# Kernel optimization log

Hardware: AMD Instinct MI355X
Metric: run time of the kernel (lower is better)

The kernel has to match this reference:

```python
"""One hybrid streaming-encoder layer with parallel head groups (Hymba-style).

Inputs:  x (BATCH, SEQ, D_MODEL) float32 residual stream,
         c (BATCH, D_MODEL) float32 per-sequence conditioning vector,
         positions (BATCH, SEQ) int32 absolute stream positions (used by rotary),
         plus all learned parameters (stacked with a leading DEPTH axis).
Output:  (BATCH, SEQ, D_MODEL).

Per layer:
  adaLN(c) -> shift/scale/gate for the mixer and channel sub-layers
  mixer:   h = RMSNorm(x)*(1+scale)+shift; one combined input projection whose columns
           are split between (A) multi-head latent attention (low-rank q / kv latents,
           decoupled rotary key, QK-norm, chunk-causal dense attention) and (B) chunked
           attention over a 9-chunk key band with clipped relative-position bias and
           QK-norm; head-group outputs concatenated -> one output projection -> gated residual
  channel: h = RMSNorm(x)*(1+scale)+shift; gated MLP with causal depthwise conv (width 3)
           between up-projection and SiLU gate -> gated residual
"""
import jax, jax.numpy as jnp
from jax import lax

D_MODEL = 1024
BATCH = 16
SEQ = 2048
DEPTH = 1

CHUNK = 64
LEFT_CHUNKS = 8
BAND = (LEFT_CHUNKS + 1) * CHUNK
Q_BLOCK = 128
MLA_HEADS = 8
MLA_Q_RANK = 256
MLA_KV_RANK = 128
MLA_NOPE = 64
MLA_ROPE = 32
MLA_QK = MLA_NOPE + MLA_ROPE
MLA_V = 64
ROPE_THETA = 10000.0
CA_HEADS = 8
CA_HEAD_DIM = 64
REL_CLIP = 128
D_MIX = MLA_HEADS * MLA_V + CA_HEADS * CA_HEAD_DIM
D_IN = MLA_Q_RANK + MLA_KV_RANK + MLA_ROPE + 3 * CA_HEADS * CA_HEAD_DIM
D_FF = 2816
CONV_WIDTH = 3
N_MOD = 6
EPS = 1e-6
NEG_INF = -1e30


def rmsnorm(x, g):
    xf = x.astype(jnp.float32)
    y = xf * lax.rsqrt(jnp.mean(xf * xf, axis=-1, keepdims=True) + EPS)
    return (y * g.astype(jnp.float32)).astype(x.dtype)


def modulate(h, shift, scale):
    return h * (1 + scale[:, None, :]) + shift[:, None, :]


def rope(x, positions):
    half = x.shape[-1] // 2
    inv = jnp.power(ROPE_THETA, -jnp.arange(half, dtype=jnp.float32) / half)
    ang = positions.astype(jnp.float32)[..., None] * inv
    cos = jnp.cos(ang)[:, :, None, :]
    sin = jnp.sin(ang)[:, :, None, :]
    xf = x.astype(jnp.float32)
    x1, x2 = xf[..., :half], xf[..., half:]
    out = jnp.concatenate([x1 * cos - x2 * sin, x2 * cos + x1 * sin], axis=-1)
    return out.astype(x.dtype)


def mla_attention(q, k, v):
    B, S, H, Dq = q.shape
    nqb = S // Q_BLOCK
    scale = Dq ** -0.5
    key_chunk = jnp.arange(S) // CHUNK
    qb = q.reshape(B, nqb, Q_BLOCK, H, Dq).swapaxes(0, 1)

    def block(args):
        qi, i = args
        s = jnp.einsum('bqhd,bkhd->bhqk', qi, k,
                       preferred_element_type=jnp.float32) * scale
        q_chunk = (i * Q_BLOCK + jnp.arange(Q_BLOCK)) // CHUNK
        mask = key_chunk[None, :] <= q_chunk[:, None]
        s = jnp.where(mask[None, None], s, NEG_INF)
        p = jax.nn.softmax(s, axis=-1).astype(v.dtype)
        return jnp.einsum('bhqk,bkhd->bqhd', p, v)

    o = lax.map(block, (qb, jnp.arange(nqb)))
    return o.swapaxes(0, 1).reshape(B, S, H * v.shape[-1])


def chunk_attention(q, k, v, rel_bias):
    B, S, H, D = q.shape
    nc = S // CHUNK
    pad = LEFT_CHUNKS * CHUNK
    scale = D ** -0.5
    k_pad = jnp.pad(k, ((0, 0), (pad, 0), (0, 0), (0, 0)))
    v_pad = jnp.pad(v, ((0, 0), (pad, 0), (0, 0), (0, 0)))
    qi = jnp.arange(CHUNK)
    kj = jnp.arange(BAND)
    rel = (pad + qi[:, None]) - kj[None, :]
    bias = rel_bias[:, jnp.clip(rel, -REL_CLIP, REL_CLIP) + REL_CLIP].astype(jnp.float32)
    qc = q.reshape(B, nc, CHUNK, H, D).swapaxes(0, 1)

    def one_chunk(args):
        qch, ci = args
        kb = lax.dynamic_slice_in_dim(k_pad, ci * CHUNK, BAND, axis=1)
        vb = lax.dynamic_slice_in_dim(v_pad, ci * CHUNK, BAND, axis=1)
        s = jnp.einsum('bqhd,bkhd->bhqk', qch, kb,
                       preferred_element_type=jnp.float32) * scale + bias[None]
        valid = kj >= (LEFT_CHUNKS - ci) * CHUNK
        s = jnp.where(valid[None, None, None, :], s, NEG_INF)
        p = jax.nn.softmax(s, axis=-1).astype(vb.dtype)
        return jnp.einsum('bhqk,bkhd->bqhd', p, vb)

    o = lax.map(one_chunk, (qc, jnp.arange(nc)))
    return o.swapaxes(0, 1).reshape(B, S, H * D)


def causal_dwconv(u, w, b):
    S = u.shape[1]
    up = jnp.pad(u, ((0, 0), (CONV_WIDTH - 1, 0), (0, 0)))
    out = up[:, 0:S] * w[0]
    for j in range(1, CONV_WIDTH):
        out = out + up[:, j:j + S] * w[j]
    return out + b


def setup_inputs(seed: int = 0) -> dict:
    key = jax.random.key(seed)
    ks = jax.random.split(key, 24)
    f32 = jnp.float32

    def nrm(k, shape, fan_in):
        return jax.random.normal(k, shape, f32) * (fan_in ** -0.5)

    def gain(k, shape):
        return 1.0 + 0.05 * jax.random.normal(k, shape, f32)

    L = DEPTH
    x = jax.random.normal(ks[0], (BATCH, SEQ, D_MODEL), f32)
    c = jax.random.normal(ks[1], (BATCH, D_MODEL), f32)
    offsets = jax.random.randint(ks[2], (BATCH, 1), 0, 4096, dtype=jnp.int32)
    positions = (offsets + jnp.arange(SEQ, dtype=jnp.int32)[None, :]).astype(jnp.int32)
    return {
        "x": x,
        "c": c,
        "positions": positions,
        "w_ada": nrm(ks[3], (L, D_MODEL, N_MOD * D_MODEL), D_MODEL),
        "b_ada": 0.02 * jax.random.normal(ks[4], (L, N_MOD * D_MODEL), f32),
        "g_attn_norm": gain(ks[5], (L, D_MODEL)),
        "w_in": nrm(ks[6], (L, D_MODEL, D_IN), D_MODEL),
        "g_q_latent": gain(ks[7], (L, MLA_Q_RANK)),
        "g_kv_latent": gain(ks[8], (L, MLA_KV_RANK)),
        "w_q_up": nrm(ks[9], (L, MLA_Q_RANK, MLA_HEADS * MLA_QK), MLA_Q_RANK),
        "w_kv_up": nrm(ks[10], (L, MLA_KV_RANK, MLA_HEADS * (MLA_NOPE + MLA_V)), MLA_KV_RANK),
        "g_mla_q": gain(ks[11], (L, MLA_QK)),
        "g_mla_k": gain(ks[12], (L, MLA_QK)),
        "g_ca_q": gain(ks[13], (L, CA_HEAD_DIM)),
        "g_ca_k": gain(ks[14], (L, CA_HEAD_DIM)),
        "rel_bias": 0.5 * jax.random.normal(ks[15], (L, CA_HEADS, 2 * REL_CLIP + 1), f32),
        "w_out": nrm(ks[16], (L, D_MIX, D_MODEL), D_MIX),
        "g_mlp_norm": gain(ks[17], (L, D_MODEL)),
        "w_up": nrm(ks[18], (L, D_MODEL, 2 * D_FF), D_MODEL),
        "conv_w": nrm(ks[19], (L, CONV_WIDTH, 2 * D_FF), CONV_WIDTH),
        "conv_b": 0.02 * jax.random.normal(ks[20], (L, 2 * D_FF), f32),
        "w_down": nrm(ks[21], (L, D_FF, D_MODEL), D_FF),
    }


def reference(x, c, positions, w_ada, b_ada, g_attn_norm, w_in, g_q_latent, g_kv_latent,
              w_q_up, w_kv_up, g_mla_q, g_mla_k, g_ca_q, g_ca_k, rel_bias, w_out,
              g_mlp_norm, w_up, conv_w, conv_b, w_down):
    B, S, _ = x.shape
    split_pts = [MLA_Q_RANK, MLA_Q_RANK + MLA_KV_RANK, MLA_Q_RANK + MLA_KV_RANK + MLA_ROPE]
    for l in range(DEPTH):
        mod = jnp.dot(jax.nn.silu(c), w_ada[l]) + b_ada[l]
        sh_a, sc_a, g_a, sh_m, sc_m, g_m = jnp.split(mod, N_MOD, axis=-1)

        h = modulate(rmsnorm(x, g_attn_norm[l]), sh_a, sc_a)
        proj = jnp.dot(h, w_in[l])
        q_lat, kv_lat, k_rope, ca_qkv = jnp.split(proj, split_pts, axis=-1)

        q = jnp.dot(rmsnorm(q_lat, g_q_latent[l]), w_q_up[l]).reshape(B, S, MLA_HEADS, MLA_QK)
        kv = jnp.dot(rmsnorm(kv_lat, g_kv_latent[l]), w_kv_up[l]).reshape(B, S, MLA_HEADS, MLA_NOPE + MLA_V)
        k_nope, v = kv[..., :MLA_NOPE], kv[..., MLA_NOPE:]
        k = jnp.concatenate(
            [k_nope, jnp.broadcast_to(k_rope[:, :, None, :], (B, S, MLA_HEADS, MLA_ROPE))], axis=-1)
        q = rmsnorm(q, g_mla_q[l])
        k = rmsnorm(k, g_mla_k[l])
        q = jnp.concatenate([q[..., :MLA_NOPE], rope(q[..., MLA_NOPE:], positions)], axis=-1)
        k = jnp.concatenate([k[..., :MLA_NOPE], rope(k[..., MLA_NOPE:], positions)], axis=-1)
        o_mla = mla_attention(q, k, v)

        ca = ca_qkv.reshape(B, S, 3, CA_HEADS, CA_HEAD_DIM)
        cq = rmsnorm(ca[:, :, 0], g_ca_q[l])
        ck = rmsnorm(ca[:, :, 1], g_ca_k[l])
        cv = ca[:, :, 2]
        o_ca = chunk_attention(cq, ck, cv, rel_bias[l])

        mixed = jnp.dot(jnp.concatenate([o_mla, o_ca], axis=-1), w_out[l])
        x = x + g_a[:, None, :] * mixed

        h = modulate(rmsnorm(x, g_mlp_norm[l]), sh_m, sc_m)
        u = causal_dwconv(jnp.dot(h, w_up[l]), conv_w[l], conv_b[l])
        gate, val = jnp.split(u, 2, axis=-1)
        x = x + g_m[:, None, :] * jnp.dot(jax.nn.silu(gate) * val, w_down[l])
    return x
```

## Files before the change

kernel.hip:

```cpp
#include <hip/hip_runtime.h>
#include <cstdio>
#include <cstdint>

#define LAS __attribute__((address_space(3)))
#define GAS __attribute__((address_space(1)))
typedef unsigned short bf16_t;
typedef short bf16x8 __attribute__((ext_vector_type(8)));
typedef short s16x4 __attribute__((ext_vector_type(4)));
typedef float f32x2 __attribute__((ext_vector_type(2)));
typedef float f32x4 __attribute__((ext_vector_type(4)));
typedef float f32x16 __attribute__((ext_vector_type(16)));
typedef unsigned u32x2 __attribute__((ext_vector_type(2)));
typedef unsigned u32x4 __attribute__((ext_vector_type(4)));
typedef __bf16 bf16x2_t __attribute__((ext_vector_type(2)));

#ifndef MK_N_LAUNCHES
#define MK_N_LAUNCHES 1
#endif

constexpr int BATCH = 16, SEQ = 2048, DM = 1024, MTOK = BATCH * SEQ;
constexpr int NMOD = 6 * DM;
constexpr int DFF = 2816, DFF2 = 5632;
constexpr float EPS = 1e-6f;
constexpr float LOG2E = 1.4426950408889634f;
// ... 332 lines not shown
                    asm volatile("" ::: "memory");
                }
        } else {
            const int bj0 = wc - 2, h0 = 2 * u.pn + bj0;
            const f32x4 g0 = *(const f32x4*)(g + 64 + 4 * fq), g1 = *(const f32x4*)(g + 80 + 4 * fq);
#pragma unroll
            for (int ai = 0; ai < 2; ++ai)
#pragma unroll
                for (int m = 0; m < 4; ++m) {
                    const size_t row = row0 + ai * 128 + m * 16;
#pragma unroll
                    for (int bj = 0; bj < 2; ++bj) *(u32x4*)(VM + row * 512 + (2 * u.pn + bj) * 64 + 32 * (wc - 2) + 8 * fq) = pack8(acc[ai][bj][m][0], acc[ai][bj][m][1]);
                    const f32x2 t = *(const LAS f32x2*)(red + (ai * 128 + m * 16 + rl0) * 8 + 2 * bj0);
                    const float rk = rsqrtf((t[0] + t[1] + SSR[row]) * (1.0f / 96.0f) + EPS);
                    const f32x4 cs = *(const f32x4*)(cosT + row * 16 + 4 * fq), sn = *(const f32x4*)(sinT + row * 16 + 4 * fq);
                    const f32x4 x1 = *(const f32x4*)(KR + row * 32 + 4 * fq) * rk * g0, x2 = *(const f32x4*)(KR + row * 32 + 16 + 4 * fq) * rk * g1;
                    bf16_t* hp = KM + row * 768 + h0 * 96;
                    *(u32x2*)(hp + 64 + 4 * fq) = pack4(x1 * cs - x2 * sn); *(u32x2*)(hp + 80 + 4 * fq) = pack4(x2 * cs + x1 * sn);
                    asm volatile("" ::: "memory");
                }
        }
    }
};

struct EpiQKV {
    static constexpr bool APERM = false;
    EpiQ q; EpiKV kv;
    __device__ __forceinline__ void operator()(const f32x4 (&acc)[2][2][4][2], const Unit& u, int wr, int wc, int fr, int fq, LAS float* red) const {
        if (u.pn < 4) q(acc, u, wr, wc, fr, fq, red);
        else { Unit v; v.pm = u.pm; v.pn = u.pn - 4; kv(acc, v, wr, wc, fr, fq, red); }
    }
};

struct EpiRes {
    static constexpr bool APERM = false;
    const float* base; float* out; const float* gate;
    __device__ __forceinline__ void operator()(const f32x4 (&acc)[2][2][4][2], const Unit& u, int wr, int wc, int fr, int fq, LAS float* red) const {
        asm volatile("" : "+v"(fr), "+v"(fq), "+s"(wr), "+s"(wc));
        const int b = u.pm >> 3; const int col0 = u.pn * 256 + wc * 32 + 8 * fq;
        f32x4 gv[2][2];
#pragma unroll
        for (int bj = 0; bj < 2; ++bj)
#pragma unroll
            for (int n = 0; n < 2; ++n) gv[bj][n] = *(const f32x4*)(gate + (size_t)b * NMOD + col0 + 128 * bj + 4 * n);
#pragma unroll
        for (int ai = 0; ai < 2; ++ai)
#pragma unroll
            for (int m = 0; m < 4; ++m) {
                const size_t off = ((size_t)u.pm * 256 + ai * 128 + wr * 64 + m * 16 + fr) * DM + col0;
#pragma unroll
                for (int bj = 0; bj < 2; ++bj)
#pragma unroll
                    for (int n = 0; n < 2; ++n) { const f32x4 xs = *(const f32x4*)(base + off + 128 * bj + 4 * n); *(f32x4*)(out + off + 128 * bj + 4 * n) = xs + gv[bj][n] * acc[ai][bj][m][n]; }
                if (m & 1) asm volatile("" ::: "memory");
            }
    }
};

__device__ __forceinline__ float dpp_shr1(float v) { return __builtin_bit_cast(float, __builtin_amdgcn_update_dpp(0, __builtin_bit_cast(int, v), 0x111, 0xF, 0xF, false)); }
__device__ __forceinline__ f32x4 dpp_shr1(f32x4 v) { f32x4 r; r[0] = dpp_shr1(v[0]); r[1] = dpp_shr1(v[1]); r[2] = dpp_shr1(v[2]); r[3] = dpp_shr1(v[3]); return r; }
struct EpiUp {
    static constexpr bool APERM = true;
    unsigned char* ws; const float *cw, *cb;
    __device__ __forceinline__ void operator()(const f32x4 (&acc)[2][2][4][2], const Unit& u, int wr, int wc, int fr, int fq, LAS float* red) const {
        asm volatile("" : "+v"(fr), "+v"(fq), "+s"(wr), "+s"(wc));
        const int j = u.pn; const int cc0 = 32 * wc + 8 * fq;
        bf16_t* const ACT = (bf16_t*)(ws + WS_ACT); float* const RAW4 = (float*)(ws + WS_RAW4);
#pragma unroll
        for (int n = 0; n < 2; ++n) {
            const int gcol = 128 * j + cc0 + 4 * n, vcol = DFF + gcol;
            const f32x4 wg0 = *(const f32x4*)(cw + gcol), wg1 = *(const f32x4*)(cw + DFF2 + gcol), wg2 = *(const f32x4*)(cw + 2 * DFF2 + gcol), bg = *(const f32x4*)(cb + gcol);
            const f32x4 wv0 = *(const f32x4*)(cw + vcol), wv1 = *(const f32x4*)(cw + DFF2 + vcol), wv2 = *(const f32x4*)(cw + 2 * DFF2 + vcol), bv = *(const f32x4*)(cb + vcol);
#pragma unroll
            for (int ai = 0; ai < 2; ++ai) {
                const size_t blk = (size_t)u.pm * 4 + 2 * ai + wr;
                const f32x4 g2s = dpp_shr1(acc[ai][0][2][n]), g3s = dpp_shr1(acc[ai][0][3][n]), v2s = dpp_shr1(acc[ai][1][2][n]), v3s = dpp_shr1(acc[ai][1][3][n]);
#pragma unroll
                for (int m = 0; m < 4; ++m) {
                    const f32x4 gr = acc[ai][0][m][n], vr = acc[ai][1][m][n];
                    const f32x4 gp1 = m == 0 ? g3s : acc[ai][0][m - 1 < 0 ? 0 : m - 1][n], gp2 = m == 0 ? g2s : (m == 1 ? g3s : acc[ai][0][m - 2 < 0 ? 0 : m - 2][n]);
                    const f32x4 vp1 = m == 0 ? v3s : acc[ai][1][m - 1 < 0 ? 0 : m - 1][n], vp2 = m == 0 ? v2s : (m == 1 ? v3s : acc[ai][1][m - 2 < 0 ? 0 : m - 2][n]);
                    const f32x4 G = wg0 * gp2 + wg1 * gp1 + wg2 * gr + bg, V = wv0 * vp2 + wv1 * vp1 + wv2 * vr + bv;
                    f32x4 a;
#pragma unroll
                    for (int e = 0; e < 4; ++e) a[e] = G[e] * __builtin_amdgcn_rcpf(1.0f + __builtin_amdgcn_exp2f(-LOG2E * G[e])) * V[e];
                    const size_t row = blk * 64 + 4 * fr + m;
// ... 6 lines not shown
    }
};

namespace att {
__device__ __forceinline__ int crow(int r, int hi) { return (r & 3) + 8 * (r >> 2) + 4 * hi; }
__device__ __forceinline__ void glds16(const void* gsrc, unsigned lds_dst) { unsigned keep;
    asm volatile("s_mov_b32 %0, m0\n\ts_mov_b32 m0, %2\n\ts_nop 0\n\tglobal_load_lds_dwordx4 %1, off\n\ts_mov_b32 m0, %0" : "=&s"(keep) : "v"(gsrc), "s"(lds_dst) : "memory"); }
__device__ __forceinline__ float max3f(float a, float b, float c) { float r; asm("v_max3_f32 %0, %1, %2, %3" : "=v"(r) : "v"(a), "v"(b), "v"(c)); return r; }
__device__ __forceinline__ float rowmax(const f32x16& p0, const f32x16& p1) {
    float a = max3f(p0[0], p0[1], p1[0]), b = max3f(p0[2], p0[3], p1[1]); a = max3f(a, p1[2], p1[3]);
#pragma unroll
    for (int r = 4; r < 16; r += 4) { a = max3f(a, p0[r], p0[r + 1]); b = max3f(b, p0[r + 2], p0[r + 3]); a = max3f(a, p1[r], p1[r + 1]); b = max3f(b, p1[r + 2], p1[r + 3]); }
    const float m = fmaxf(a, b);
    auto rr = __builtin_amdgcn_permlane32_swap(__float_as_uint(m), __float_as_uint(m), false, false);
    return fmaxf(__uint_as_float(rr[0]), __uint_as_float(rr[1]));
}
typedef short v4i16_t __attribute__((ext_vector_type(4)));
__device__ __forceinline__ s16x4 vtr(const LAS unsigned char* p) { return __builtin_bit_cast(s16x4, __builtin_amdgcn_ds_read_tr16_b64_v4i16((LAS v4i16_t*)p)); }
__device__ __forceinline__ void pv(f32x16* o, const LAS unsigned char* vp, bf16x8 pa0, bf16x8 pa1, bf16x8 pa2, bf16x8 pa3) {
#pragma unroll
    for (int d0 = 0; d0 < 2; ++d0) { s16x4 lo[4], hi[4];
        __builtin_amdgcn_sched_barrier(0);
#pragma unroll
        for (int ks = 0; ks < 4; ++ks) { lo[ks] = vtr(vp + d0 * 4096 + ks * 1024); hi[ks] = vtr(vp + d0 * 4096 + ks * 1024 + 512); }
#define PK(k) (bf16x8){lo[k][0], lo[k][1], lo[k][2], lo[k][3], hi[k][0], hi[k][1], hi[k][2], hi[k][3]}
        o[d0] = __builtin_amdgcn_mfma_f32_32x32x16_bf16(pa0, PK(0), o[d0], 0, 0, 0);
        o[d0] = __builtin_amdgcn_mfma_f32_32x32x16_bf16(pa1, PK(1), o[d0], 0, 0, 0);
        o[d0] = __builtin_amdgcn_mfma_f32_32x32x16_bf16(pa2, PK(2), o[d0], 0, 0, 0);
        o[d0] = __builtin_amdgcn_mfma_f32_32x32x16_bf16(pa3, PK(3), o[d0], 0, 0, 0);
#undef PK
    }
}
constexpr int NSLOT = 4;
constexpr int ATT_LDS_BYTES = NSLOT * 12288 + NSLOT * 8192 + 8 * 256 + 8 * 4096 + 2048;

template <int DQK, bool CA, int THR>
__device__ __forceinline__ void attn_unit(int tid, int b, int h, int u, const bf16_t* Q, const bf16_t* K, const bf16_t* V, bf16_t* O, const float* relb, LAS unsigned char* shm) {
    constexpr int ND = DQK / 16, NCH = DQK / 8, KSLOT = NCH * 1024, VSLOT = 8192;
    constexpr int NP = (DQK == 96) ? 3 : 2;
    constexpr int LDS_K = 0, LDS_V = NSLOT * KSLOT, LDS_WS = LDS_V + NSLOT * VSLOT, LDS_OST = LDS_WS + 8 * 256, LDS_TAB = LDS_OST + 8 * 4096;
    constexpr int LDQ = CA ? 512 : 768, LDV = 512, LDO = 1024, OCOL = CA ? 512 : 0;
    const int lane = tid & 63, r32 = lane & 31, hi = lane >> 5; const int wid = __builtin_amdgcn_readfirstlane(tid >> 6);
    const bool grpB = wid >= 4;
    const long rowbase = (long)b * SEQ; const int q0 = u * 256;
    const bf16_t* Qw = Q + (rowbase + q0 + wid * 32) * LDQ + h * DQK;
    const bf16_t* Kh = K + rowbase * LDQ + h * DQK; const bf16_t* Vh = V + rowbase * LDV + h * 64;
    const unsigned lds0 = (unsigned)(uintptr_t)shm;
    LAS float* wsf = (LAS float*)(shm + LDS_WS) + wid * 64;
    LAS float* tab = (LAS float*)(shm + LDS_TAB);
    const int t0 = CA ? (4 * u - 8 > 0 ? 4 * u - 8 : 0) : 0, t1 = 4 * u + 3, cw = 4 * u + (wid >> 1);
    const bf16_t* ksrc = Kh + (long)lane * LDQ + wid * 8;
    const bf16_t* ksrc2 = Kh + (long)lane * LDQ + (8 + (wid & 3)) * 8;
    const bf16_t* vsrc = Vh + (long)(16 * (wid & 3) + (lane >> 2)) * LDV + (wid >> 2) * 32 + (lane & 3) * 8;
#define DMA_TILE(t, s) do { glds16(ksrc + (long)(t) * 64 * LDQ, (unsigned)__builtin_amdgcn_readfirstlane(lds0 + LDS_K + (s) * KSLOT + wid * 1024)); \
        if (DQK == 96) glds16(ksrc2 + (long)(t) * 64 * LDQ, (unsigned)__builtin_amdgcn_readfirstlane(lds0 + LDS_K + (s) * KSLOT + (8 + (wid & 3)) * 1024)); \
        glds16(vsrc + (long)(t) * 64 * LDV, (unsigned)__builtin_amdgcn_readfirstlane(lds0 + LDS_V + (s) * VSLOT + wid * 1024)); } while (0)
#define TVALID(t) (CA ? ((t) <= cw && (t) >= cw - 8) : ((t) <= cw))
    if (CA) { for (int i = tid; i < 320; i += 512) tab[i] = relb[h * 257 + (i < 256 ? i : 256)] * LOG2E; }
    bf16x8 qr[ND];
#pragma unroll
    for (int d0 = 0; d0 < ND; ++d0) qr[d0] = *(const bf16x8*)(Qw + (long)r32 * LDQ + d0 * 16 + hi * 8);
    DMA_TILE(t0, 0); DMA_TILE(t0 + 1, 1);
#pragma unroll
    for (int d0 = 0; d0 < ND; ++d0) asm volatile("" :: "v"(qr[d0]));
    float mrun = -1e30f, l_reg = 0.f; f32x16 o[2]; o[0] = f32x16{}; o[1] = f32x16{};
    f32x16 pb0 = f32x16{}, pb1 = f32x16{};
    const LAS unsigned char* vp0 = shm + LDS_V + ((lane >> 4) & 1) * 32 + (lane & 3) * 8 + (4 * hi + ((lane & 15) >> 2)) * 64;
    const LAS unsigned char* kp0 = shm + LDS_K + hi * 1024 + r32 * 16;
#define QK_TILE(p0, p1, t, s) do { __builtin_amdgcn_sched_barrier(0); p0 = f32x16{}; p1 = f32x16{}; const LAS unsigned char* kb = kp0 + (s) * KSLOT; \
        _Pragma("unroll") for (int d0 = 0; d0 < ND; ++d0) { const bf16x8 b0 = *(const LAS bf16x8*)(kb + d0 * 2048), b1 = *(const LAS bf16x8*)(kb + d0 * 2048 + 512); \
            p0 = __builtin_amdgcn_mfma_f32_32x32x16_bf16(b0, qr[d0], p0, 0, 0, 0); p1 = __builtin_amdgcn_mfma_f32_32x32x16_bf16(b1, qr[d0], p1, 0, 0, 0); } \
        if (CA) { const int dist = cw - (t); \
            if (dist >= 3) { const float c = tab[256]; _Pragma("unroll") for (int r = 0; r < 16; ++r) { p0[r] += c; p1[r] += c; } } \
            else { const int bi = 64 * dist + 32 * (wid & 1) + r32 + 128 - 4 * hi; \
                _Pragma("unroll") for (int r = 0; r < 16; ++r) { p0[r] += tab[bi - ((r & 3) + 8 * (r >> 2))]; p1[r] += tab[bi - 32 - ((r & 3) + 8 * (r >> 2))]; } } } } while (0)
#define SM_PV(p0, p1, s) do { __builtin_amdgcn_sched_barrier(0); const float rm = rowmax(p0, p1); \
        if (__any(rm > mrun + (float)THR)) { const float mn = fmaxf(mrun, rm), f = __builtin_amdgcn_exp2f(mrun - mn); mrun = mn; l_reg *= f; \
            if (hi == 0) wsf[r32] = f; \
            _Pragma("unroll") for (int r = 0; r < 16; ++r) { const float fr_ = wsf[crow(r, hi)]; o[0][r] *= fr_; o[1][r] *= fr_; } } \
        float sacc = 0.f; \
        _Pragma("unroll") for (int r = 0; r < 16; ++r) { p0[r] = __builtin_amdgcn_exp2f(p0[r] - mrun); p1[r] = __builtin_amdgcn_exp2f(p1[r] - mrun); sacc += p0[r] + p1[r]; } \
        l_reg += sacc; __builtin_amdgcn_sched_barrier(0); \
        const u32x4 pw0 = {cvtpk(p0[0], p0[1]), cvtpk(p0[2], p0[3]), cvtpk(p0[4], p0[5]), cvtpk(p0[6], p0[7])}; \
        const u32x4 pw1 = {cvtpk(p0[8], p0[9]), cvtpk(p0[10], p0[11]), cvtpk(p0[12], p0[13]), cvtpk(p0[14], p0[15])}; \
        const u32x4 pw2 = {cvtpk(p1[0], p1[1]), cvtpk(p1[2], p1[3]), cvtpk(p1[4], p1[5]), cvtpk(p1[6], p1[7])}; \
        const u32x4 pw3 = {cvtpk(p1[8], p1[9]), cvtpk(p1[10], p1[11]), cvtpk(p1[12], p1[13]), cvtpk(p1[14], p1[15])}; \
        pv(o, vp0 + (s) * VSLOT, __builtin_bit_cast(bf16x8, pw0), __builtin_bit_cast(bf16x8, pw1), __builtin_bit_cast(bf16x8, pw2), __builtin_bit_cast(bf16x8, pw3)); } while (0)
    for (int t = t0; t <= t1; ++t) {
        const int s = (t - t0) & (NSLOT - 1);
        if (t + 1 <= t1) asm volatile("s_waitcnt vmcnt(%0) lgkmcnt(0)\n\ts_barrier" :: "n"(NP) : "memory");
        else asm volatile("s_waitcnt vmcnt(0) lgkmcnt(0)\n\ts_barrier" ::: "memory");
        if (t + 2 <= t1) DMA_TILE(t + 2, (s + 2) & (NSLOT - 1));
        if (!grpB) { if (TVALID(t)) { f32x16 a0, a1; QK_TILE(a0, a1, t, s); SM_PV(a0, a1, s); } }
        else { if (t > t0 && TVALID(t - 1)) SM_PV(pb0, pb1, (s + NSLOT - 1) & (NSLOT - 1)); if (TVALID(t)) QK_TILE(pb0, pb1, t, s); }
    }
    if (grpB && TVALID(t1)) SM_PV(pb0, pb1, (t1 - t0) & (NSLOT - 1));
    { auto rr = __builtin_amdgcn_permlane32_swap(__float_as_uint(l_reg), __float_as_uint(l_reg), false, false); l_reg = __uint_as_float(rr[0]) + __uint_as_float(rr[1]); }
    if (hi == 0) wsf[32 + r32] = l_reg;
    float rli[16];
#pragma unroll
    for (int r = 0; r < 16; ++r) rli[r] = __builtin_amdgcn_rcpf(wsf[32 + crow(r, hi)]);
    bf16_t* Ow = O + (rowbase + q0 + wid * 32) * LDO + OCOL + h * 64;
    { LAS bf16_t* stg = (LAS bf16_t*)(shm + LDS_OST) + wid * 2048;
#pragma unroll
        for (int r = 0; r < 16; ++r) { const int orow = crow(r, hi);
#pragma unroll
            for (int d0 = 0; d0 < 2; ++d0) { const unsigned w = cvtpk(o[d0][r] * rli[r], 0.f); stg[orow * 64 + d0 * 32 + r32] = (bf16_t)(w & 0xffffu); } }
#pragma unroll
        for (int i = 0; i < 4; ++i) { const int row = i * 8 + (lane >> 3), ch = lane & 7; const u32x4 v = *(const LAS u32x4*)(stg + row * 64 + ch * 8); *(u32x4*)(Ow + (long)row * LDO + ch * 8) = v; } }
    asm volatile("s_waitcnt lgkmcnt(0)\n\ts_barrier" ::: "memory");
#undef DMA_TILE
#undef TVALID
#undef QK_TILE
#undef SM_PV
}
}

constexpr int NWAVES = 8;
constexpr int NPHASE = 10;
constexpr int N_LAUNCHES = MK_N_LAUNCHES;
static_assert(N_LAUNCHES == 1 || N_LAUNCHES == NPHASE, "MK_N_LAUNCHES is 1 or 10");

constexpr int RING_BYTES = 131072, LDSCTL_OFF = RING_BYTES, MISC_OFF = LDSCTL_OFF + 320, XL_OFF = LDSCTL_OFF + 1024, LDS_BYTES = 147456;
static_assert(XL_OFF + 8192 <= LDS_BYTES && att::ATT_LDS_BYTES <= RING_BYTES, "LDS map");

typedef GAS unsigned gu32;
#define RLX_AGENT __ATOMIC_RELAXED, __HIP_MEMORY_SCOPE_AGENT

#define XB_TMO      128
#define XB_XCNT(j)  (256  + 64 * (j))
#define XB_XSUB(j)  (1280 + 64 * (j))
#define XB_XGEN(j)  (2304 + 64 * (j))
#define XB_TOP      3328
#define XB_TOPGEN   3392
#define XCD_BAR_WORDS 3456
#define XB_SPIN_CAP (1u << 18)
__device__ __forceinline__ unsigned xb_ld(unsigned* p)              { return __hip_atomic_load(p, __ATOMIC_RELAXED, __HIP_MEMORY_SCOPE_AGENT); }
__device__ __forceinline__ unsigned xb_add(unsigned* p, unsigned v) { return __hip_atomic_fetch_add(p, v, __ATOMIC_RELAXED, __HIP_MEMORY_SCOPE_AGENT); }
__device__ __forceinline__ unsigned xb_xcc_id() { return (unsigned)__builtin_amdgcn_s_getreg((3 << 11) | 20) & 0xFu; }
#define XB_SPIN(cond, bar) do { unsigned _sp = 0; while (cond) { __builtin_amdgcn_s_sleep(1); \
    if ((++_sp & 255u) == 0u) { if (xb_ld(&(bar)[XB_TMO])) break; if (_sp > XB_SPIN_CAP) { atomicAdd(&(bar)[XB_TMO], 1u); break; } } } } while (0)
struct XcdBarrier { unsigned* bar; unsigned x; volatile LAS unsigned* st; };
__device__ __forceinline__ XcdBarrier xcd_barrier_post(unsigned* bar, volatile LAS unsigned* st) {
    XcdBarrier b; b.bar = bar; b.x = xb_xcc_id(); b.st = st;
    if (threadIdx.x == 0) (void)xb_add(&bar[XB_XCNT(b.x)], 1u);
    return b;
}
// ... 39 lines not shown
    __syncthreads();
}

struct Args { const void* in[22]; float* out; unsigned char* ws; int ph_lo, ph_hi, li, pad; };
#define ARGF(k) ((const float*)args.in[k])
struct Frame {
    LAS unsigned char* lds; LAS float* xl;
    int tid, lane, wave, vcu, G;
    unsigned char* ws;
};

template <int WHICH> __device__ __forceinline__ int wmap(int n) {
    if (WHICH == 0) {
        if (n < 256) return n;
        if (n < 512) { const int c = n - 256; return c < 160 ? 256 + c : -1; }
        if (n < 1536) { const int t4 = (n - 512) >> 8, which = t4 >> 1, jj = t4 & 1, c = (n - 512) & 255, bj = c >> 7, wc = (c >> 5) & 3, i = c & 31; return 416 + which * 512 + (4 * jj + wc) * 64 + 32 * bj + i; }
        return 416 + 1024 + (n - 1536);
    } else if (WHICH == 1) {
        const int pn = n >> 8, c = n & 255, bj = c >> 7, wc = (c >> 5) & 3, i = c & 31, head = 2 * pn + bj;
        if (wc < 2) return head * 96 + 32 * wc + i;
        if (wc == 2) { const int fq = i >> 3, nn = (i >> 2) & 1, e = i & 3; return head * 96 + 64 + 4 * fq + e + 16 * nn; }
        return -1;
    } else if (WHICH == 2) {
        const int pn = n >> 8, c = n & 255, bj = c >> 7, wc = (c >> 5) & 3, i = c & 31, head = 2 * pn + bj;
        return wc < 2 ? head * 128 + 32 * wc + i : head * 128 + 64 + 32 * (wc - 2) + i;
    } else if (WHICH == 4) {
        const int j = n >> 8, c = n & 255; return c < 128 ? 128 * j + c : DFF + 128 * j + (c - 128);
    }
    return n;
}
template <int WHICH> __device__ __forceinline__ void cvt_item(const float* W, int K, int N, bf16_t* WT, int KP, int NP, LAS float* scr, int item, int lane) {
    const int nblk = NP / 32, kb = item / nblk, nb = item % nblk, k0 = 64 * kb, n0 = 32 * nb;
    const int src = wmap<WHICH>(n0 + (lane & 31)); const bool live = (src >= 0) && (k0 < K);
#pragma unroll 8
    for (int i = 0; i < 32; ++i) { const int kk = 2 * i + (lane >> 5); scr[kk * 33 + (lane & 31)] = live ? W[(size_t)(k0 + kk) * N + src] : 0.f; }
    asm volatile("s_waitcnt lgkmcnt(0)" ::: "memory");
    const int c = lane & 7;
#pragma unroll
    for (int j = 0; j < 4; ++j) { const int n = (lane >> 3) + 8 * j; const LAS float* s = scr + (8 * c) * 33 + n;
        u32x4 o; o.x = cvtpk(s[0 * 33], s[1 * 33]); o.y = cvtpk(s[2 * 33], s[3 * 33]); o.z = cvtpk(s[4 * 33], s[5 * 33]); o.w = cvtpk(s[6 * 33], s[7 * 33]);
        *(u32x4*)(WT + (size_t)(n0 + n) * KP + k0 + 8 * c) = o; }
    asm volatile("s_waitcnt lgkmcnt(0)" ::: "memory");
}
__device__ __forceinline__ void p0_prologue(Frame& F, const Args& args) {
    LAS float* scr = (LAS float*)(F.lds) + F.wave * 4096;
    const int gw = F.vcu * NWAVES + F.wave, NGW = F.G * NWAVES;
    constexpr int I0 = 16 * 64, I1 = 4 * 32, I2 = 4 * 32, I3 = 16 * 32, I4 = 16 * 176, I5 = 44 * 32;
    constexpr int NITEMS = I0 + I1 + I2 + I3 + I4 + I5;
    for (int it = gw; it < NITEMS; it += NGW) {
        int r = it;
        if (r < I0) { cvt_item<0>(ARGF(6), 1024, 1952, (bf16_t*)(F.ws + WS_WIN), 1024, 2048, scr, r, F.lane); continue; } r -= I0;
        if (r < I1) { cvt_item<1>(ARGF(9), 256, 768, (bf16_t*)(F.ws + WS_WQUP), 256, 1024, scr, r, F.lane); continue; } r -= I1;
        if (r < I2) { cvt_item<2>(ARGF(10), 128, 1024, (bf16_t*)(F.ws + WS_WKVUP), 256, 1024, scr, r, F.lane); continue; } r -= I2;
        if (r < I3) { cvt_item<3>(ARGF(16), 1024, 1024, (bf16_t*)(F.ws + WS_WOUT), 1024, 1024, scr, r, F.lane); continue; } r -= I3;
        if (r < I4) { cvt_item<4>(ARGF(18), 1024, DFF2, (bf16_t*)(F.ws + WS_WUP), 1024, DFF2, scr, r, F.lane); continue; } r -= I4;
        cvt_item<5>(ARGF(21), DFF, 1024, (bf16_t*)(F.ws + WS_WDOWN), DFF, 1024, scr, r, F.lane);
    }
    {
        float* cosT = (float*)(F.ws + WS_COS); float* sinT = (float*)(F.ws + WS_SIN);
        const int gt = F.vcu * (NWAVES * 64) + F.tid, NT = F.G * NWAVES * 64;
        for (int idx = gt; idx < MTOK * 16; idx += NT) {
            const int m = idx >> 4, i = idx & 15;
            const float inv = __builtin_amdgcn_exp2f(-(float)i * (13.287712379549449f / 16.0f));
            const float ang = (float)((const int*)args.in[2])[m] * inv;
            const float n = rintf(ang * 0.15915494309189535f);
            float r = fmaf(-n, 6.2831854820251465f, ang); r = fmaf(-n, -1.7484555e-7f, r);
            cosT[idx] = __cosf(r); sinT[idx] = __sinf(r);
        }
// ... 89 lines not shown
    float* MOD = (float*)(ws + WS_MOD);
    bf16_t* XN = (bf16_t*)(ws + WS_XN);

#define REFRESH_TID() do { int t_ = threadIdx.x; asm volatile("" : "+v"(t_)); t_ &= 511; F.tid = t_; F.lane = t_ & 63; } while (0)
    if (IN(0)) { REFRESH_TID(); p0_mod(F, args); if (BOTH(0)) GRID_BAR(); }
    if (IN(1)) { REFRESH_TID(); p0_prologue(F, args); norm_rows(F, ARGF(0), ARGF(5), 0, DM, XN); if (BOTH(1)) GRID_BAR(); }
    if (IN(2)) {
        pg8::Gemm g{XN, (const bf16_t*)(ws + WS_WIN), MTOK, 2048, 1024, nullptr, 1 << 30}; pg8::StaticOrder S; S.init(MTOK, 2048, F.G, (int)blockIdx.x);
        EpiIn E{ws, ARGF(7), ARGF(8), ARGF(13), ARGF(14)};
        pg8::gemm_phase(F.lds, F.xl, g, S, E);
        if (BOTH(2)) GRID_BAR();
    }
    if (IN(3)) {
        pg8::Gemm g{(const bf16_t*)(ws + WS_QLN), (const bf16_t*)(ws + WS_WQUP), MTOK, 2048, 256, (const bf16_t*)(ws + WS_KVLN), 4}; pg8::StaticOrder S; S.init(MTOK, 2048, F.G, (int)blockIdx.x);
        EpiQKV E{EpiQ{ws, ARGF(11)}, EpiKV{ws, ARGF(12)}};
        pg8::gemm_phase(F.lds, F.xl, g, S, E);
        if (BOTH(3)) GRID_BAR();
    }
    if (IN(4)) {
        bf16_t* OM = (bf16_t*)(ws + WS_OM);
        int atid = threadIdx.x; asm volatile("" : "+v"(atid)); atid &= 511;
        for (int i = 0; ; ++i) {
            int kind, bh, qb;
            if (F.G == 256) { if (i >= 8) break; bh = F.vcu >> 1; const int par = F.vcu & 1;
                if (i < 4) { kind = 0; const int s = 2 * par + (i >> 1); qb = (i & 1) ? 7 - s : s; } else { kind = 1; qb = 2 * (i - 4) + par; } }
            else { const int j = F.vcu + i * F.G; if (j >= 2048) break; kind = j >> 10; bh = (j & 1023) >> 3; qb = j & 7; }
            if (kind == 0) att::attn_unit<96, false, 8>(atid, bh >> 3, bh & 7, qb, (const bf16_t*)(ws + WS_QM), (const bf16_t*)(ws + WS_KM), (const bf16_t*)(ws + WS_VM), OM, nullptr, F.lds);
            else att::attn_unit<64, true, 8>(atid, bh >> 3, bh & 7, qb, (const bf16_t*)(ws + WS_CQ), (const bf16_t*)(ws + WS_CK), (const bf16_t*)(ws + WS_CV), OM, ARGF(15), F.lds);
        }
        if (BOTH(4)) GRID_BAR();
    }
    if (IN(5)) {
        pg8::Gemm g{(const bf16_t*)(ws + WS_OM), (const bf16_t*)(ws + WS_WOUT), MTOK, 1024, 1024, nullptr, 1 << 30}; pg8::StaticOrder S; S.init(MTOK, 1024, F.G, (int)blockIdx.x);
        EpiRes E{ARGF(0), (float*)(ws + WS_X1), MOD + 2 * DM};
        pg8::gemm_phase(F.lds, F.xl, g, S, E);
        if (BOTH(5)) GRID_BAR();
    }
    if (IN(6)) { REFRESH_TID(); norm_rows(F, (const float*)(ws + WS_X1), ARGF(17), 3 * DM, 4 * DM, XN); if (BOTH(6)) GRID_BAR(); }
    if (IN(7)) {
        pg8::Gemm g{XN, (const bf16_t*)(ws + WS_WUP), MTOK, DFF2, 1024, nullptr, 1 << 30}; pg8::StaticOrder S; S.init(MTOK, DFF2, F.G, (int)blockIdx.x);
        EpiUp E{ws, ARGF(19), ARGF(20)};
        pg8::gemm_phase(F.lds, F.xl, g, S, E);
        if (BOTH(7)) GRID_BAR();
    }
    if (IN(8)) { REFRESH_TID(); conv_fixup(F, args); if (BOTH(8)) GRID_BAR(); }
    if (IN(9)) {
        pg8::Gemm g{(const bf16_t*)(ws + WS_ACT), (const bf16_t*)(ws + WS_WDOWN), MTOK, 1024, DFF, nullptr, 1 << 30}; pg8::StaticOrder S; S.init(MTOK, 1024, F.G, (int)blockIdx.x);
        EpiRes E{(const float*)(ws + WS_X1), args.out, MOD + 5 * DM};
        pg8::gemm_phase(F.lds, F.xl, g, S, E);
    }
#undef IN
#undef BOTH
}

extern "C" void kernel_launch(void* const* d_in, const int* in_sizes, int n_in, void* d_out, int out_size, void* d_ws, size_t ws_size, hipStream_t stream) {
    static int grid = 0;
    if (grid == 0) {
        if (n_in != 22 || in_sizes[0] != MTOK * DM || out_size != MTOK * DM || ws_size < WS_END) {
            fprintf(stderr, "kernel_launch: unexpected shapes (n_in %d, in0 %d, out %d, ws %zu); nothing launched\n", n_in, n_in > 0 ? in_sizes[0] : -1, out_size, ws_size); grid = -1; return; }
        int dev = 0, cus = 0, per_cu = 0;
        if (hipGetDevice(&dev) != hipSuccess || hipDeviceGetAttribute(&cus, hipDeviceAttributeMultiprocessorCount, dev) != hipSuccess) { grid = -1; return; }
        if (hipFuncSetAttribute((const void*)fwd_kernel, hipFuncAttributeMaxDynamicSharedMemorySize, LDS_BYTES) != hipSuccess) { fprintf(stderr, "kernel_launch: hipFuncSetAttribute failed\n"); grid = -1; return; }
        if (hipOccupancyMaxActiveBlocksPerMultiprocessor(&per_cu, (const void*)fwd_kernel, NWAVES * 64, LDS_BYTES) != hipSuccess || per_cu < 1)
            fprintf(stderr, "kernel_launch: note: occupancy query reports %d workgroups per CU\n", per_cu);
        (void)hipGetLastError();
        grid = cus;
    }
    if (grid < 0) return;
    Args a{};
    for (int i = 0; i < 22; ++i) a.in[i] = d_in[i];
    a.out = (float*)d_out; a.ws = (unsigned char*)d_ws;
#ifndef PROBE_DUP
#define PROBE_DUP -1
#endif
    const int nl = (PROBE_DUP >= 0) ? 2 : N_LAUNCHES;
    for (int li = 0; li < nl; ++li) {
        if (hipMemsetAsync((char*)d_ws + WS_CTL, 0, CTL_ZERO_BYTES, stream) != hipSuccess) { fprintf(stderr, "kernel_launch: memset failed\n"); return; }
        a.ph_lo = (N_LAUNCHES == 1) ? 0 : li; a.ph_hi = (N_LAUNCHES == 1) ? NPHASE : li + 1; a.li = li;
        if (PROBE_DUP >= 0) { a.ph_lo = li == 0 ? 0 : PROBE_DUP; a.ph_hi = li == 0 ? PROBE_DUP + 1 : NPHASE; }
        hipLaunchKernelGGL(fwd_kernel, dim3(grid), dim3(NWAVES * 64), LDS_BYTES, stream, a);
        const hipError_t le = hipPeekAtLastError();
// ... 4 lines not shown
```

Baseline: 1.272 ms.

## Software-pipeline attention: overlap QK MFMA of next tile with softmax and PV of previous

Restructures the attention unit loop so that every wave interleaves the QK^T MFMAs for tile tau with the exp/pack of the previous tile's scores, and the PV MFMAs with the exponentials of the current scores. It uses a 3-slot K/V LDS ring with K prefetched three tiles ahead and V one tile ahead, and masks invalid tiles with -inf initial accumulators instead of branching. This replaces the earlier split where only half the waves were skewed. Separately, weight conversion now batches global loads with nontemporal hints, and EpiRes gains an unused nontemporal template option. The change adds register pressure and intricate barrier/vmcnt accounting that could hurt occupancy or correctness.

```diff
diff --git a/kernel.hip b/kernel.hip
--- a/kernel.hip
+++ b/kernel.hip
@@ -388,7 +388,7 @@
     }
 };
 
-struct EpiRes {
+template <bool NT> struct EpiRes {
     static constexpr bool APERM = false;
     const float* base; float* out; const float* gate;
     __device__ __forceinline__ void operator()(const f32x4 (&acc)[2][2][4][2], const Unit& u, int wr, int wc, int fr, int fq, LAS float* red) const {
@@ -407,7 +407,9 @@
 #pragma unroll
                 for (int bj = 0; bj < 2; ++bj)
 #pragma unroll
-                    for (int n = 0; n < 2; ++n) { const f32x4 xs = *(const f32x4*)(base + off + 128 * bj + 4 * n); *(f32x4*)(out + off + 128 * bj + 4 * n) = xs + gv[bj][n] * acc[ai][bj][m][n]; }
+                    for (int n = 0; n < 2; ++n) { const f32x4* sp = (const f32x4*)(base + off + 128 * bj + 4 * n); f32x4* dp = (f32x4*)(out + off + 128 * bj + 4 * n);
+                        if (NT) { const f32x4 xs = __builtin_nontemporal_load(sp); __builtin_nontemporal_store(xs + gv[bj][n] * acc[ai][bj][m][n], dp); }
+                        else { const f32x4 xs = *sp; *dp = xs + gv[bj][n] * acc[ai][bj][m][n]; } }
                 if (m & 1) asm volatile("" ::: "memory");
             }
     }
@@ -480,69 +482,113 @@
     }
 }
 constexpr int NSLOT = 4;
-constexpr int ATT_LDS_BYTES = NSLOT * 12288 + NSLOT * 8192 + 8 * 256 + 8 * 4096 + 2048;
+constexpr int ATT_LDS_BYTES = 3 * 12288 + 3 * 8192 + 8 * 256 + 8 * 4096 + 2048;
 
 template <int DQK, bool CA, int THR>
 __device__ __forceinline__ void attn_unit(int tid, int b, int h, int u, const bf16_t* Q, const bf16_t* K, const bf16_t* V, bf16_t* O, const float* relb, LAS unsigned char* shm) {
-    constexpr int ND = DQK / 16, NCH = DQK / 8, KSLOT = NCH * 1024, VSLOT = 8192;
-    constexpr int NP = (DQK == 96) ? 3 : 2;
-    constexpr int LDS_K = 0, LDS_V = NSLOT * KSLOT, LDS_WS = LDS_V + NSLOT * VSLOT, LDS_OST = LDS_WS + 8 * 256, LDS_TAB = LDS_OST + 8 * 4096;
+    constexpr int ND = DQK / 16, NG = 2 * ND, NCH = DQK / 8, KSLOT = NCH * 1024, VSLOT = 8192, NS = 3;
+    constexpr int NPK = (DQK == 96) ? 2 : 1, NP = NPK + 1;
+    constexpr int LDS_K = 0, LDS_V = NS * KSLOT, LDS_WS = LDS_V + NS * VSLOT, LDS_OST = LDS_WS + 8 * 256, LDS_TAB = LDS_OST + 8 * 4096;
     constexpr int LDQ = CA ? 512 : 768, LDV = 512, LDO = 1024, OCOL = CA ? 512 : 0;
     const int lane = tid & 63, r32 = lane & 31, hi = lane >> 5; const int wid = __builtin_amdgcn_readfirstlane(tid >> 6);
-    const bool grpB = wid >= 4;
     const long rowbase = (long)b * SEQ; const int q0 = u * 256;
     const bf16_t* Qw = Q + (rowbase + q0 + wid * 32) * LDQ + h * DQK;
-    const bf16_t* Kh = K + rowbase * LDQ + h * DQK; const bf16_t* Vh = V + rowbase * LDV + h * 64;
     const unsigned lds0 = (unsigned)(uintptr_t)shm;
     LAS float* wsf = (LAS float*)(shm + LDS_WS) + wid * 64;
     LAS float* tab = (LAS float*)(shm + LDS_TAB);
     const int t0 = CA ? (4 * u - 8 > 0 ? 4 * u - 8 : 0) : 0, t1 = 4 * u + 3, cw = 4 * u + (wid >> 1);
+    const int NT = t1 - t0 + 1;
+    const bf16_t* Kh = K + (rowbase + (long)t0 * 64) * LDQ + h * DQK; const bf16_t* Vh = V + (rowbase + (long)t0 * 64) * LDV + h * 64;
     const bf16_t* ksrc = Kh + (long)lane * LDQ + wid * 8;
     const bf16_t* ksrc2 = Kh + (long)lane * LDQ + (8 + (wid & 3)) * 8;
     const bf16_t* vsrc = Vh + (long)(16 * (wid & 3) + (lane >> 2)) * LDV + (wid >> 2) * 32 + (lane & 3) * 8;
-#define DMA_TILE(t, s) do { glds16(ksrc + (long)(t) * 64 * LDQ, (unsigned)__builtin_amdgcn_readfirstlane(lds0 + LDS_K + (s) * KSLOT + wid * 1024)); \
-        if (DQK == 96) glds16(ksrc2 + (long)(t) * 64 * LDQ, (unsigned)__builtin_amdgcn_readfirstlane(lds0 + LDS_K + (s) * KSLOT + (8 + (wid & 3)) * 1024)); \
-        glds16(vsrc + (long)(t) * 64 * LDV, (unsigned)__builtin_amdgcn_readfirstlane(lds0 + LDS_V + (s) * VSLOT + wid * 1024)); } while (0)
-#define TVALID(t) (CA ? ((t) <= cw && (t) >= cw - 8) : ((t) <= cw))
+#define SBAR() __builtin_amdgcn_sched_barrier(0)
+#define PIN(x) asm volatile("" : "+v"(x))
+#define DMA_K(tau, sl) do { glds16(ksrc + (long)(tau) * 64 * LDQ, (unsigned)__builtin_amdgcn_readfirstlane(lds0 + LDS_K + (sl) * KSLOT + wid * 1024)); \
+        if (DQK == 96) glds16(ksrc2 + (long)(tau) * 64 * LDQ, (unsigned)__builtin_amdgcn_readfirstlane(lds0 + LDS_K + (sl) * KSLOT + (8 + (wid & 3)) * 1024)); } while (0)
+#define DMA_V(tau, sl) glds16(vsrc + (long)(tau) * 64 * LDV, (unsigned)__builtin_amdgcn_readfirstlane(lds0 + LDS_V + (sl) * VSLOT + wid * 1024))
+#define WAIT_BAR(N) asm volatile("s_waitcnt vmcnt(%0) lgkmcnt(0)\n\ts_barrier" :: "n"(N) : "memory")
+#define TVALID(tau) (CA ? ((tau) + t0 <= cw && (tau) + t0 >= cw - 8) : ((tau) + t0 <= cw))
     if (CA) { for (int i = tid; i < 320; i += 512) tab[i] = relb[h * 257 + (i < 256 ? i : 256)] * LOG2E; }
+    DMA_K(0, 0); DMA_V(0, 0); DMA_K(1, 1); DMA_K(2, 2);
     bf16x8 qr[ND];
 #pragma unroll
     for (int d0 = 0; d0 < ND; ++d0) qr[d0] = *(const bf16x8*)(Qw + (long)r32 * LDQ + d0 * 16 + hi * 8);
-    DMA_TILE(t0, 0); DMA_TILE(t0 + 1, 1);
 #pragma unroll
     for (int d0 = 0; d0 < ND; ++d0) asm volatile("" :: "v"(qr[d0]));
     float mrun = -1e30f, l_reg = 0.f; f32x16 o[2]; o[0] = f32x16{}; o[1] = f32x16{};
-    f32x16 pb0 = f32x16{}, pb1 = f32x16{};
     const LAS unsigned char* vp0 = shm + LDS_V + ((lane >> 4) & 1) * 32 + (lane & 3) * 8 + (4 * hi + ((lane & 15) >> 2)) * 64;
     const LAS unsigned char* kp0 = shm + LDS_K + hi * 1024 + r32 * 16;
-#define QK_TILE(p0, p1, t, s) do { __builtin_amdgcn_sched_barrier(0); p0 = f32x16{}; p1 = f32x16{}; const LAS unsigned char* kb = kp0 + (s) * KSLOT; \
-        _Pragma("unroll") for (int d0 = 0; d0 < ND; ++d0) { const bf16x8 b0 = *(const LAS bf16x8*)(kb + d0 * 2048), b1 = *(const LAS bf16x8*)(kb + d0 * 2048 + 512); \
-            p0 = __builtin_amdgcn_mfma_f32_32x32x16_bf16(b0, qr[d0], p0, 0, 0, 0); p1 = __builtin_amdgcn_mfma_f32_32x32x16_bf16(b1, qr[d0], p1, 0, 0, 0); } \
-        if (CA) { const int dist = cw - (t); \
-            if (dist >= 3) { const float c = tab[256]; _Pragma("unroll") for (int r = 0; r < 16; ++r) { p0[r] += c; p1[r] += c; } } \
+    bf16x8 kf[NG]; s16x4 vlo[8], vhi[8]; u32x4 pw0, pw1, pw2, pw3; f32x16 pA0, pA1, pB0, pB1; bool resc = false;
+#define BIAS_TILE(P0, P1, tau) do { if (CA) { const int dist = cw - ((tau) + t0); \
+            if (dist >= 3 || dist < 0) { const float c = tab[256]; _Pragma("unroll") for (int r = 0; r < 16; ++r) { P0[r] += c; P1[r] += c; } } \
             else { const int bi = 64 * dist + 32 * (wid & 1) + r32 + 128 - 4 * hi; \
-                _Pragma("unroll") for (int r = 0; r < 16; ++r) { p0[r] += tab[bi - ((r & 3) + 8 * (r >> 2))]; p1[r] += tab[bi - 32 - ((r & 3) + 8 * (r >> 2))]; } } } } while (0)
-#define SM_PV(p0, p1, s) do { __builtin_amdgcn_sched_barrier(0); const float rm = rowmax(p0, p1); \
-        if (__any(rm > mrun + (float)THR)) { const float mn = fmaxf(mrun, rm), f = __builtin_amdgcn_exp2f(mrun - mn); mrun = mn; l_reg *= f; \
-            if (hi == 0) wsf[r32] = f; \
-            _Pragma("unroll") for (int r = 0; r < 16; ++r) { const float fr_ = wsf[crow(r, hi)]; o[0][r] *= fr_; o[1][r] *= fr_; } } \
-        float sacc = 0.f; \
-        _Pragma("unroll") for (int r = 0; r < 16; ++r) { p0[r] = __builtin_amdgcn_exp2f(p0[r] - mrun); p1[r] = __builtin_amdgcn_exp2f(p1[r] - mrun); sacc += p0[r] + p1[r]; } \
-        l_reg += sacc; __builtin_amdgcn_sched_barrier(0); \
-        const u32x4 pw0 = {cvtpk(p0[0], p0[1]), cvtpk(p0[2], p0[3]), cvtpk(p0[4], p0[5]), cvtpk(p0[6], p0[7])}; \
-        const u32x4 pw1 = {cvtpk(p0[8], p0[9]), cvtpk(p0[10], p0[11]), cvtpk(p0[12], p0[13]), cvtpk(p0[14], p0[15])}; \
-        const u32x4 pw2 = {cvtpk(p1[0], p1[1]), cvtpk(p1[2], p1[3]), cvtpk(p1[4], p1[5]), cvtpk(p1[6], p1[7])}; \
-        const u32x4 pw3 = {cvtpk(p1[8], p1[9]), cvtpk(p1[10], p1[11]), cvtpk(p1[12], p1[13]), cvtpk(p1[14], p1[15])}; \
-        pv(o, vp0 + (s) * VSLOT, __builtin_bit_cast(bf16x8, pw0), __builtin_bit_cast(bf16x8, pw1), __builtin_bit_cast(bf16x8, pw2), __builtin_bit_cast(bf16x8, pw3)); } while (0)
-    for (int t = t0; t <= t1; ++t) {
-        const int s = (t - t0) & (NSLOT - 1);
-        if (t + 1 <= t1) asm volatile("s_waitcnt vmcnt(%0) lgkmcnt(0)\n\ts_barrier" :: "n"(NP) : "memory");
-        else asm volatile("s_waitcnt vmcnt(0) lgkmcnt(0)\n\ts_barrier" ::: "memory");
-        if (t + 2 <= t1) DMA_TILE(t + 2, (s + 2) & (NSLOT - 1));
-        if (!grpB) { if (TVALID(t)) { f32x16 a0, a1; QK_TILE(a0, a1, t, s); SM_PV(a0, a1, s); } }
-        else { if (t > t0 && TVALID(t - 1)) SM_PV(pb0, pb1, (s + NSLOT - 1) & (NSLOT - 1)); if (TVALID(t)) QK_TILE(pb0, pb1, t, s); }
-    }
-    if (grpB && TVALID(t1)) SM_PV(pb0, pb1, (t1 - t0) & (NSLOT - 1));
+                _Pragma("unroll") for (int r = 0; r < 16; ++r) { P0[r] += tab[bi - ((r & 3) + 8 * (r >> 2))]; P1[r] += tab[bi - 32 - ((r & 3) + 8 * (r >> 2))]; } } } } while (0)
+#define DECIDE(P0, P1) do { const float rm = rowmax(P0, P1); resc = false; \
+        if (__any(rm > mrun + (float)THR)) { const float mn = fmaxf(mrun, rm), f = __builtin_amdgcn_exp2f(mrun - mn); mrun = mn; l_reg *= f; if (hi == 0) wsf[r32] = f; resc = true; } } while (0)
+#define RESC() do { if (resc) { _Pragma("unroll") for (int r = 0; r < 16; ++r) { const float fr_ = wsf[crow(r, hi)]; o[0][r] *= fr_; o[1][r] *= fr_; } } } while (0)
+#define VRD(i, vp_) do { vlo[i] = vtr((vp_) + ((i) >> 2) * 4096 + ((i) & 3) * 1024); vhi[i] = vtr((vp_) + ((i) >> 2) * 4096 + ((i) & 3) * 1024 + 512); } while (0)
+#define VFR(i) (bf16x8){vlo[i][0], vlo[i][1], vlo[i][2], vlo[i][3], vhi[i][0], vhi[i][1], vhi[i][2], vhi[i][3]}
+#define PEL(P0, P1, e) ((e) < 16 ? P0[(e) & 15] : P1[(e) & 15])
+#define PWSET(w, val) do { if ((w) < 4) pw0[(w) & 3] = (val); else if ((w) < 8) pw1[(w) & 3] = (val); else if ((w) < 12) pw2[(w) & 3] = (val); else pw3[(w) & 3] = (val); } while (0)
+#define PWGET(k) ((k) == 0 ? pw0 : (k) == 1 ? pw1 : (k) == 2 ? pw2 : pw3)
+#define PHASE_A(C0, C1, P0, P1, tau, vsl) do { const LAS unsigned char* vp_ = vp0 + (vsl) * VSLOT; float sacc = 0.f; \
+        const float ci_ = TVALID(tau) ? 0.f : -INFINITY; f32x16 cz_; _Pragma("unroll") for (int r = 0; r < 16; ++r) cz_[r] = ci_; SBAR(); \
+        _Pragma("unroll") for (int i = 0; i < NG; ++i) { \
+            if (i < 8) { VRD((i >> 1) + 4 * (i & 1), vp_); SBAR(); } \
+            if ((i & 1) == 0) C0 = __builtin_amdgcn_mfma_f32_32x32x16_bf16(kf[i], qr[i >> 1], i < 2 ? cz_ : C0, 0, 0, 0); \
+            else C1 = __builtin_amdgcn_mfma_f32_32x32x16_bf16(kf[i], qr[i >> 1], i < 2 ? cz_ : C1, 0, 0, 0); \
+            _Pragma("unroll") for (int e = (32 * i) / NG; e < (32 * (i + 1)) / NG; ++e) sacc += PEL(P0, P1, e); \
+            PIN(sacc); \
+            _Pragma("unroll") for (int w = (16 * i) / NG; w < (16 * (i + 1)) / NG; ++w) PWSET(w, cvtpk(PEL(P0, P1, 2 * w), PEL(P0, P1, 2 * w + 1))); \
+            PIN(pw0); PIN(pw1); PIN(pw2); PIN(pw3); SBAR(); } \
+        l_reg += sacc; } while (0)
+#define PHASE_B(C0, C1, GL, ksl) do { const LAS unsigned char* kb_ = kp0 + (ksl) * KSLOT; \
+        _Pragma("unroll") for (int j = 0; j < 8; ++j) { \
+            if (GL) { _Pragma("unroll") for (int rr = (NG * j) / 8; rr < (NG * (j + 1)) / 8; ++rr) kf[rr] = *(const LAS bf16x8*)(kb_ + (rr >> 1) * 2048 + (rr & 1) * 512); SBAR(); } \
+            o[j & 1] = __builtin_amdgcn_mfma_f32_32x32x16_bf16(__builtin_bit_cast(bf16x8, PWGET(j >> 1)), VFR((j >> 1) + 4 * (j & 1)), o[j & 1], 0, 0, 0); \
+            _Pragma("unroll") for (int e = 4 * j; e < 4 * j + 4; ++e) { if (e < 16) C0[e & 15] = __builtin_amdgcn_exp2f(C0[e & 15] - mrun); else C1[e & 15] = __builtin_amdgcn_exp2f(C1[e & 15] - mrun); } \
+            PIN(C0); PIN(C1); SBAR(); } } while (0)
+    WAIT_BAR(1 + 2 * NPK);
+    { const float ci_ = TVALID(0) ? 0.f : -INFINITY; f32x16 cz_;
+#pragma unroll
+      for (int r = 0; r < 16; ++r) cz_[r] = ci_;
+#pragma unroll
+      for (int d0 = 0; d0 < ND; ++d0) { const bf16x8 b0 = *(const LAS bf16x8*)(kp0 + d0 * 2048), b1 = *(const LAS bf16x8*)(kp0 + d0 * 2048 + 512);
+          pA0 = __builtin_amdgcn_mfma_f32_32x32x16_bf16(b0, qr[d0], d0 == 0 ? cz_ : pA0, 0, 0, 0); pA1 = __builtin_amdgcn_mfma_f32_32x32x16_bf16(b1, qr[d0], d0 == 0 ? cz_ : pA1, 0, 0, 0); } }
+    BIAS_TILE(pA0, pA1, 0); DECIDE(pA0, pA1);
+#pragma unroll
+    for (int r = 0; r < 16; ++r) { pA0[r] = __builtin_amdgcn_exp2f(pA0[r] - mrun); pA1[r] = __builtin_amdgcn_exp2f(pA1[r] - mrun); }
+    WAIT_BAR(0);
+    DMA_K(3, 0); DMA_V(1, 1);
+#pragma unroll
+    for (int rr = 0; rr < NG; ++rr) kf[rr] = *(const LAS bf16x8*)(kp0 + 1 * KSLOT + (rr >> 1) * 2048 + (rr & 1) * 512);
+    WAIT_BAR(NP);
+    int sl_prev = 0, sl_cur = 1, sl_next = 2;
+#define ROT() do { sl_prev = sl_cur; sl_cur = sl_next; sl_next = (sl_next == NS - 1) ? 0 : sl_next + 1; } while (0)
+#define STEP(C0, C1, P0, P1, tau, GK, GV, GL) do { SBAR(); \
+        PHASE_A(C0, C1, P0, P1, tau, sl_prev); \
+        if (GK) DMA_K((tau) + 3, sl_cur); if (GV) DMA_V((tau) + 1, sl_next); \
+        BIAS_TILE(C0, C1, tau); DECIDE(C0, C1); SBAR(); \
+        PHASE_B(C0, C1, GL, sl_next); } while (0)
+#define ENDW(tau) do { if ((tau) + 3 < NT) { WAIT_BAR(NP); } else if ((tau) + 2 < NT) { WAIT_BAR(1); } else { WAIT_BAR(0); } } while (0)
+    int tau = 1;
+    for (; tau + 5 < NT; tau += 2) {
+        STEP(pB0, pB1, pA0, pA1, tau, true, true, true);     WAIT_BAR(NP); RESC(); ROT();
+        STEP(pA0, pA1, pB0, pB1, tau + 1, true, true, true); WAIT_BAR(NP); RESC(); ROT();
+    }
+    for (; tau + 1 < NT; tau += 2) {
+        STEP(pB0, pB1, pA0, pA1, tau, (tau + 3 < NT), (tau + 1 < NT), (tau + 1 < NT));     ENDW(tau);     RESC(); ROT();
+        STEP(pA0, pA1, pB0, pB1, tau + 1, (tau + 4 < NT), (tau + 2 < NT), (tau + 2 < NT)); ENDW(tau + 1); RESC(); ROT();
+    }
+    STEP(pB0, pB1, pA0, pA1, NT - 1, false, false, false); RESC();
+    { float sacc = 0.f;
+#pragma unroll
+      for (int r = 0; r < 16; ++r) sacc += pB0[r] + pB1[r];
+      l_reg += sacc;
+      pw0 = (u32x4){cvtpk(pB0[0], pB0[1]), cvtpk(pB0[2], pB0[3]), cvtpk(pB0[4], pB0[5]), cvtpk(pB0[6], pB0[7])}; pw1 = (u32x4){cvtpk(pB0[8], pB0[9]), cvtpk(pB0[10], pB0[11]), cvtpk(pB0[12], pB0[13]), cvtpk(pB0[14], pB0[15])};
+      pw2 = (u32x4){cvtpk(pB1[0], pB1[1]), cvtpk(pB1[2], pB1[3]), cvtpk(pB1[4], pB1[5]), cvtpk(pB1[6], pB1[7])}; pw3 = (u32x4){cvtpk(pB1[8], pB1[9]), cvtpk(pB1[10], pB1[11]), cvtpk(pB1[12], pB1[13]), cvtpk(pB1[14], pB1[15])};
+      pv(o, vp0 + sl_cur * VSLOT, __builtin_bit_cast(bf16x8, pw0), __builtin_bit_cast(bf16x8, pw1), __builtin_bit_cast(bf16x8, pw2), __builtin_bit_cast(bf16x8, pw3)); }
     { auto rr = __builtin_amdgcn_permlane32_swap(__float_as_uint(l_reg), __float_as_uint(l_reg), false, false); l_reg = __uint_as_float(rr[0]) + __uint_as_float(rr[1]); }
     if (hi == 0) wsf[32 + r32] = l_reg;
     float rli[16];
@@ -557,10 +603,25 @@
 #pragma unroll
         for (int i = 0; i < 4; ++i) { const int row = i * 8 + (lane >> 3), ch = lane & 7; const u32x4 v = *(const LAS u32x4*)(stg + row * 64 + ch * 8); *(u32x4*)(Ow + (long)row * LDO + ch * 8) = v; } }
     asm volatile("s_waitcnt lgkmcnt(0)\n\ts_barrier" ::: "memory");
-#undef DMA_TILE
+#undef SBAR
+#undef PIN
+#undef DMA_K
+#undef DMA_V
+#undef WAIT_BAR
 #undef TVALID
-#undef QK_TILE
-#undef SM_PV
+#undef BIAS_TILE
+#undef DECIDE
+#undef RESC
+#undef VRD
+#undef VFR
+#undef PEL
+#undef PWSET
+#undef PWGET
+#undef PHASE_A
+#undef PHASE_B
+#undef ROT
+#undef STEP
+#undef ENDW
 }
 }
 
@@ -666,8 +727,11 @@
 template <int WHICH> __device__ __forceinline__ void cvt_item(const float* W, int K, int N, bf16_t* WT, int KP, int NP, LAS float* scr, int item, int lane) {
     const int nblk = NP / 32, kb = item / nblk, nb = item % nblk, k0 = 64 * kb, n0 = 32 * nb;
     const int src = wmap<WHICH>(n0 + (lane & 31)); const bool live = (src >= 0) && (k0 < K);
-#pragma unroll 8
-    for (int i = 0; i < 32; ++i) { const int kk = 2 * i + (lane >> 5); scr[kk * 33 + (lane & 31)] = live ? W[(size_t)(k0 + kk) * N + src] : 0.f; }
+    float wv[32];
+#pragma unroll
+    for (int i = 0; i < 32; ++i) { const int kk = 2 * i + (lane >> 5); wv[i] = live ? __builtin_nontemporal_load(W + (size_t)(k0 + kk) * N + src) : 0.f; }
+#pragma unroll
+    for (int i = 0; i < 32; ++i) { const int kk = 2 * i + (lane >> 5); scr[kk * 33 + (lane & 31)] = wv[i]; }
     asm volatile("s_waitcnt lgkmcnt(0)" ::: "memory");
     const int c = lane & 7;
 #pragma unroll
@@ -823,7 +887,7 @@
     }
     if (IN(5)) {
         pg8::Gemm g{(const bf16_t*)(ws + WS_OM), (const bf16_t*)(ws + WS_WOUT), MTOK, 1024, 1024, nullptr, 1 << 30}; pg8::StaticOrder S; S.init(MTOK, 1024, F.G, (int)blockIdx.x);
-        EpiRes E{ARGF(0), (float*)(ws + WS_X1), MOD + 2 * DM};
+        EpiRes<false> E{ARGF(0), (float*)(ws + WS_X1), MOD + 2 * DM};
         pg8::gemm_phase(F.lds, F.xl, g, S, E);
         if (BOTH(5)) GRID_BAR();
     }
@@ -837,7 +901,7 @@
     if (IN(8)) { REFRESH_TID(); conv_fixup(F, args); if (BOTH(8)) GRID_BAR(); }
     if (IN(9)) {
         pg8::Gemm g{(const bf16_t*)(ws + WS_ACT), (const bf16_t*)(ws + WS_WDOWN), MTOK, 1024, DFF, nullptr, 1 << 30}; pg8::StaticOrder S; S.init(MTOK, 1024, F.G, (int)blockIdx.x);
-        EpiRes E{(const float*)(ws + WS_X1), args.out, MOD + 5 * DM};
+        EpiRes<false> E{(const float*)(ws + WS_X1), args.out, MOD + 5 * DM};
         pg8::gemm_phase(F.lds, F.xl, g, S, E);
     }
 #undef IN
```

New measurement: 1.219 ms. 1.04x faster.
